# Kernel optimization log

Hardware: AMD Instinct MI355X
Metric: run time of the kernel (lower is better)

The kernel has to match this reference:

```python
"""Hybrid parallel-head-group backbone block for a latent diffusion / flow-matching generator.

Each layer: adaLN modulation -> RMSNorm -> one combined input projection whose columns feed three head groups
(multi-head latent attention with 2-D axial rotary key, 2-D neighbourhood attention with relative position bias,
Fourier token mixing) -> concatenation -> one output projection -> gated residual; then adaLN -> RMSNorm -> gated
MLP with centred depthwise convolution -> gated residual. Context tokens are an un-noised prefix processed by the
same weights (modulated by c_ctx), reading only context tokens; latent tokens read latent + context tokens.

Inputs: x (BATCH, SEQ, D_MODEL), c (BATCH, D_MODEL), ctx (BATCH, CTX_LEN, D_MODEL), c_ctx (D_MODEL,),
per-layer weights stacked on a leading DEPTH axis, g_final (D_MODEL,).
Output: latent stream (BATCH, SEQ, D_MODEL).
"""
import jax, jax.numpy as jnp
from jax import lax
import numpy as np

D_MODEL = 2048
BATCH = 4
SEQ = 4096
DEPTH = 2

GRID_W = 64
CTX_LEN = 256
EPS = 1e-6

MLA_HEADS = 8
MLA_NOPE = 128
MLA_ROPE = 64
MLA_V = 128
MLA_Q_RANK = 512
MLA_KV_RANK = 512
MLA_SCALE = (MLA_NOPE + MLA_ROPE) ** -0.5
ROPE_BASE = 10000.0

NA_HEADS = 4
NA_HEAD_DIM = 128
NA_KH = 8
NA_KW = 16
NA_SCALE = NA_HEAD_DIM ** -0.5

FN_GROUPS = 4
FN_CH = 128

MLA_WIDTH = MLA_HEADS * MLA_V
NA_WIDTH = NA_HEADS * NA_HEAD_DIM
FN_WIDTH = FN_GROUPS * FN_CH
MIX_WIDTH = MLA_WIDTH + NA_WIDTH + FN_WIDTH
IN_SPLITS = (MLA_Q_RANK, MLA_KV_RANK, MLA_ROPE, NA_WIDTH, NA_WIDTH, NA_WIDTH, FN_WIDTH)
IN_COLS = sum(IN_SPLITS)

D_FF = 5632
CONV_W = 3
Q_BLOCK = 128


def rmsnorm(x, g):
    xf = x.astype(jnp.float32)
    y = xf * lax.rsqrt(jnp.mean(xf * xf, axis=-1, keepdims=True) + EPS)
    return (y * g.astype(jnp.float32)).astype(x.dtype)


def split_columns(u):
    offs = np.cumsum(IN_SPLITS)[:-1].tolist()
    return jnp.split(u, offs, axis=-1)


def axial_angles(rows, cols):
    n = MLA_ROPE // 4
    freqs = ROPE_BASE ** (-jnp.arange(n, dtype=jnp.float32) / n)
    ang_r = rows.astype(jnp.float32)[:, None, None] * freqs
    ang_c = cols.astype(jnp.float32)[:, None, None] * freqs
    return ang_r, ang_c


def rotate(x, ang):
    n = x.shape[-1] // 2
    x1, x2 = x[..., :n], x[..., n:]
    cos, sin = jnp.cos(ang).astype(x.dtype), jnp.sin(ang).astype(x.dtype)
    return jnp.concatenate([x1 * cos - x2 * sin, x2 * cos + x1 * sin], axis=-1)


def axial_rope(x, ang_r, ang_c):
    h = x.shape[-1] // 2
    return jnp.concatenate([rotate(x[..., :h], ang_r), rotate(x[..., h:], ang_c)], axis=-1)


def mla_qkv(c_q, c_kv, k_r, g_q, w_uq, g_kv, w_ukv, angles):
    B, L, _ = c_q.shape
    q = (rmsnorm(c_q, g_q) @ w_uq).reshape(B, L, MLA_HEADS, MLA_NOPE + MLA_ROPE)
    kv = (rmsnorm(c_kv, g_kv) @ w_ukv).reshape(B, L, MLA_HEADS, MLA_NOPE + MLA_V)
    q_nope, q_rope = q[..., :MLA_NOPE], q[..., MLA_NOPE:]
    k_nope, v = kv[..., :MLA_NOPE], kv[..., MLA_NOPE:]
    k_rope = k_r[:, :, None, :]
    if angles is not None:
        q_rope = axial_rope(q_rope, *angles)
        k_rope = axial_rope(k_rope, *angles)
    q = jnp.concatenate([q_nope, q_rope], axis=-1)
    k = jnp.concatenate([k_nope, jnp.broadcast_to(k_rope, (B, L, MLA_HEADS, MLA_ROPE))], axis=-1)
    return q, k, v


def blocked_attention(q, k, v, scale):
    B, L, H, dq = q.shape
    dv = v.shape[-1]
    nb = L // Q_BLOCK
    qb = q.reshape(B, nb, Q_BLOCK, H, dq).transpose(1, 0, 2, 3, 4)

    def one_block(qi):
        s = jnp.einsum('bqhd,bkhd->bhqk', qi, k, preferred_element_type=jnp.float32) * scale
        p = jax.nn.softmax(s, axis=-1).astype(v.dtype)
        return jnp.einsum('bhqk,bkhd->bqhd', p, v)

    o = lax.map(one_block, qb)
    return o.transpose(1, 0, 2, 3, 4).reshape(B, L, H * dv)


def neighborhood_attention(q, k, v, k_ctx, v_ctx, rpb):
    B, S, H, d = q.shape
    rows = S // GRID_W
    kh = min(NA_KH, rows)
    qg = q.reshape(B, rows, GRID_W, H, d)
    kg = k.reshape(B, rows, GRID_W, H, d)
    vg = v.reshape(B, rows, GRID_W, H, d)
    w_idx = jnp.arange(GRID_W)
    col_start = jnp.clip(w_idx - NA_KW // 2, 0, GRID_W - NA_KW)
    col_idx = col_start[:, None] + jnp.arange(NA_KW)
    rel_col = col_idx - w_idx[:, None] + (NA_KW - 1)
    nwin = kh * NA_KW

    def one_row(r):
        rs = jnp.clip(r - kh // 2, 0, rows - kh)
        q_r = lax.dynamic_index_in_dim(qg, r, axis=1, keepdims=False)
        k_rows = lax.dynamic_slice_in_dim(kg, rs, kh, axis=1)
        v_rows = lax.dynamic_slice_in_dim(vg, rs, kh, axis=1)
        k_win = k_rows[:, :, col_idx]
        v_win = v_rows[:, :, col_idx]
        rel_row = rs + jnp.arange(kh) - r + (NA_KH - 1)
        bias = rpb[:, rel_row[None, :, None], rel_col[:, None, :]]
        s_win = jnp.einsum('bwhd,bawjhd->bhwaj', q_r, k_win, preferred_element_type=jnp.float32) * NA_SCALE
        s_win = s_win + bias.astype(jnp.float32)
        s_ctx = jnp.einsum('bwhd,bchd->bhwc', q_r, k_ctx, preferred_element_type=jnp.float32) * NA_SCALE
        s = jnp.concatenate([s_win.reshape(B, H, GRID_W, nwin), s_ctx], axis=-1)
        p = jax.nn.softmax(s, axis=-1).astype(v.dtype)
        p_win = p[..., :nwin].reshape(B, H, GRID_W, kh, NA_KW)
        p_ctx = p[..., nwin:]
        return (jnp.einsum('bhwaj,bawjhd->bwhd', p_win, v_win)
                + jnp.einsum('bhwc,bchd->bwhd', p_ctx, v_ctx))

    o = lax.map(one_row, jnp.arange(rows))
    return o.transpose(1, 0, 2, 3, 4).reshape(B, S, H * d)


def fourier_mix(f, w_fnet):
    B, L, _ = f.shape
    fg = f.reshape(B, L, FN_GROUPS, FN_CH).astype(jnp.float32)
    spec = jnp.fft.fft2(fg, axes=(1, 3), norm='ortho').real.astype(f.dtype)
    return jnp.einsum('blgc,gcd->blgd', spec, w_fnet).reshape(B, L, FN_WIDTH)


def conv_ffn(h, w_up, conv_w, conv_b, w_down):
    L = h.shape[1]
    u = h @ w_up
    up = jnp.pad(u, ((0, 0), (CONV_W // 2, CONV_W // 2), (0, 0)))
    u = sum(up[:, j:j + L] * conv_w[j] for j in range(CONV_W)) + conv_b
    gate, val = jnp.split(u, 2, axis=-1)
    return (jax.nn.silu(gate) * val) @ w_down


def heads(t, n_heads):
    B, L, _ = t.shape
    return t.reshape(B, L, n_heads, -1)


def setup_inputs(seed: int = 0) -> dict:
    key = jax.random.key(seed)
    ks = jax.random.split(key, 24)
    D = D_MODEL

    def nrm(k, shape, scale):
        return jax.random.normal(k, shape, jnp.float32) * scale

    return {
        'x': nrm(ks[0], (BATCH, SEQ, D), 1.0),
        'c': nrm(ks[1], (BATCH, D), 1.0),
        'ctx': nrm(ks[2], (BATCH, CTX_LEN, D), 1.0),
        'c_ctx': nrm(ks[3], (D,), 1.0),
        'w_mod': nrm(ks[4], (DEPTH, D, 6 * D), D ** -0.5),
        'b_mod': nrm(ks[5], (DEPTH, 6 * D), 0.02),
        'g_attn': 1.0 + nrm(ks[6], (DEPTH, D), 0.02),
        'g_ffn': 1.0 + nrm(ks[7], (DEPTH, D), 0.02),
        'w_in': nrm(ks[8], (DEPTH, D, IN_COLS), D ** -0.5),
        'g_q': 1.0 + nrm(ks[9], (DEPTH, MLA_Q_RANK), 0.02),
        'w_uq': nrm(ks[10], (DEPTH, MLA_Q_RANK, MLA_HEADS * (MLA_NOPE + MLA_ROPE)), MLA_Q_RANK ** -0.5),
        'g_kv': 1.0 + nrm(ks[11], (DEPTH, MLA_KV_RANK), 0.02),
        'w_ukv': nrm(ks[12], (DEPTH, MLA_KV_RANK, MLA_HEADS * (MLA_NOPE + MLA_V)), MLA_KV_RANK ** -0.5),
        'na_rpb': nrm(ks[13], (DEPTH, NA_HEADS, 2 * NA_KH - 1, 2 * NA_KW - 1), 0.1),
        'w_fnet': nrm(ks[14], (DEPTH, FN_GROUPS, FN_CH, FN_CH), FN_CH ** -0.5),
        'w_out': nrm(ks[15], (DEPTH, MIX_WIDTH, D), MIX_WIDTH ** -0.5),
        'w_up': nrm(ks[16], (DEPTH, D, 2 * D_FF), D ** -0.5),
        'conv_w': nrm(ks[17], (DEPTH, CONV_W, 2 * D_FF), CONV_W ** -0.5),
        'conv_b': nrm(ks[18], (DEPTH, 2 * D_FF), 0.02),
        'w_down': nrm(ks[19], (DEPTH, D_FF, D), D_FF ** -0.5),
        'g_final': 1.0 + nrm(ks[20], (D,), 0.02),
    }


def reference(x, c, ctx, c_ctx, w_mod, b_mod, g_attn, g_ffn, w_in, g_q, w_uq, g_kv, w_ukv,
              na_rpb, w_fnet, w_out, w_up, conv_w, conv_b, w_down, g_final):
    S = x.shape[1]
    pos = jnp.arange(S)
    angles = axial_angles(pos // GRID_W, pos % GRID_W)
    xc = ctx
    mod_in = jax.nn.silu(c)
    modc_in = jax.nn.silu(c_ctx)

    for l in range(DEPTH):
        ctx_out = l < DEPTH - 1
        sh1, sc1, gt1, sh2, sc2, gt2 = jnp.split((mod_in @ w_mod[l] + b_mod[l])[:, None, :], 6, axis=-1)
        csh1, csc1, cgt1, csh2, csc2, cgt2 = jnp.split(modc_in @ w_mod[l] + b_mod[l], 6, axis=-1)

        h = rmsnorm(x, g_attn[l]) * (1 + sc1) + sh1
        hc = rmsnorm(xc, g_attn[l]) * (1 + csc1) + csh1
        cq, ckv, kr, qn, kn, vn, f = split_columns(h @ w_in[l])
        cq_c, ckv_c, kr_c, qn_c, kn_c, vn_c, f_c = split_columns(hc @ w_in[l])

        q_m, k_m, v_m = mla_qkv(cq, ckv, kr, g_q[l], w_uq[l], g_kv[l], w_ukv[l], angles)
        q_mc, k_mc, v_mc = mla_qkv(cq_c, ckv_c, kr_c, g_q[l], w_uq[l], g_kv[l], w_ukv[l], None)
        o_mla = blocked_attention(q_m, jnp.concatenate([k_m, k_mc], axis=1),
                                  jnp.concatenate([v_m, v_mc], axis=1), MLA_SCALE)
        kn_c, vn_c = heads(kn_c, NA_HEADS), heads(vn_c, NA_HEADS)
        o_na = neighborhood_attention(heads(qn, NA_HEADS), heads(kn, NA_HEADS), heads(vn, NA_HEADS),
                                      kn_c, vn_c, na_rpb[l])
        o_fn = fourier_mix(f, w_fnet[l])
        x = x + gt1 * (jnp.concatenate([o_mla, o_na, o_fn], axis=-1) @ w_out[l])

        if ctx_out:
            o_mla_c = blocked_attention(q_mc, k_mc, v_mc, MLA_SCALE)
            o_na_c = blocked_attention(heads(qn_c, NA_HEADS), kn_c, vn_c, NA_SCALE)
            o_fn_c = fourier_mix(f_c, w_fnet[l])
            xc = xc + cgt1 * (jnp.concatenate([o_mla_c, o_na_c, o_fn_c], axis=-1) @ w_out[l])

        h2 = rmsnorm(x, g_ffn[l]) * (1 + sc2) + sh2
        x = x + gt2 * conv_ffn(h2, w_up[l], conv_w[l], conv_b[l], w_down[l])
        if ctx_out:
            h2c = rmsnorm(xc, g_ffn[l]) * (1 + csc2) + csh2
            xc = xc + cgt2 * conv_ffn(h2c, w_up[l], conv_w[l], conv_b[l], w_down[l])

    return rmsnorm(x, g_final)
```

## Files before the change

### kernel.hip

```cpp
#include <hip/hip_runtime.h>
#include <hip/hip_cooperative_groups.h>
#include <cstdio>
namespace cg = cooperative_groups;

#define LAS __attribute__((address_space(3)))
#define DI __device__ __forceinline__
typedef unsigned short bf16_t;
typedef short bf16x8 __attribute__((ext_vector_type(8)));
typedef short s16x4 __attribute__((ext_vector_type(4)));
typedef float f32x4 __attribute__((ext_vector_type(4)));
typedef float f32x2 __attribute__((ext_vector_type(2)));
typedef float f32x16 __attribute__((ext_vector_type(16)));
typedef unsigned u32x4 __attribute__((ext_vector_type(4)));
typedef unsigned u32x2 __attribute__((ext_vector_type(2)));
typedef __bf16 bfv2 __attribute__((ext_vector_type(2)));

constexpr int D = 2048, NB = 4, SEQ = 4096, CTXL = 256, ML = NB * SEQ, MC = NB * CTXL, MT = ML + MC;
constexpr int INC = 3136, UC = 3328;
constexpr int U_CQ = 0, U_CKV = 512, U_QN = 1024, U_KN = 1536, U_VN = 2048, U_F = 2560, U_KR = 3072;
constexpr int DFF = 5632, KEYS = SEQ + CTXL;
constexpr float EPS = 1e-6f, LOG2E = 1.4426950408889634f;
constexpr int NT = 512;
constexpr int LDS_BYTES = 136 * 1024;

// ... 205 lines not shown
    }
};
DI float row_rstd(const float* ssq, int row, int which) { const f32x4 a = *(const f32x4*)(ssq + (size_t)row * 16 + which * 8), b = *(const f32x4*)(ssq + (size_t)row * 16 + which * 8 + 4);
    const float s = ((a[0] + a[1]) + (a[2] + a[3])) + ((b[0] + b[1]) + (b[2] + b[3])); return __builtin_amdgcn_rsqf(s * (1.f / 512.f) + EPS); }
struct EpiQ {
    static constexpr bool PERM = true;
    bf16_t* Q; const float* ssq; const f32x2* rope; float scale;
    DI void operator()(AccRef acc, const Unit& u, int wr, int wc, int fr, int fq) const {
        const int rowb = u.pm * 256 + wr * 64 + fr;
#pragma unroll
        for (int ai = 0; ai < 2; ++ai)
#pragma unroll
            for (int m = 0; m < 4; ++m) { const int row = rowb + ai * 128 + m * 16; const float rs = row_rstd(ssq, row, 0) * scale;
#pragma unroll
                for (int bj = 0; bj < 2; ++bj) { const int c32 = 256 * u.pn + 128 * bj + 32 * wc; f32x4 v0 = acc[ai][bj][m][0] * rs, v1 = acc[ai][bj][m][1] * rs;
                    if (((c32 >> 6) % 3) == 2 && row < ML) rope8(v0, v1, row, (c32 >> 5) & 1, fq, fq * 16 + fr, rope);
                    *(u32x4*)(Q + (size_t)row * 1536 + c32 + 8 * fq) = pk8(v0, v1); } }
    }
};
struct EpiKV {
    static constexpr bool PERM = true;
    bf16_t* KN; bf16_t* VT; const float* ssq;
    DI void operator()(AccRef acc, const Unit& u, int wr, int wc, int fr, int fq) const {
        const int pn = u.pn, rowb = u.pm * 256 + wr * 64 + fr;
#pragma unroll
        for (int ai = 0; ai < 2; ++ai)
#pragma unroll
            for (int m = 0; m < 4; ++m) { const int row = rowb + ai * 128 + m * 16; const float rs = row_rstd(ssq, row, 1); int b, key; row_bk(row, b, key);
#pragma unroll
                for (int bj = 0; bj < 2; ++bj) {
                    if (pn < 4) { *(u32x4*)(KN + (size_t)row * 1024 + 256 * pn + 128 * bj + 32 * wc + 8 * fq) = pk8(acc[ai][bj][m][0] * rs, acc[ai][bj][m][1] * rs); }
                    else { const int h = 2 * (pn - 4) + bj;
#pragma unroll
                        for (int n = 0; n < 2; ++n) { bf16_t* dst = VT + ((size_t)((b * 8 + h) * 128 + 32 * wc + 8 * fq + 4 * n)) * KEYS + key;
#pragma unroll
                            for (int j = 0; j < 4; ++j) dst[(size_t)j * KEYS] = f2bf(acc[ai][bj][m][n][j] * rs); } } } }
    }
};
struct EpiY {
    static constexpr bool PERM = true;
    bf16_t* YT; bf16_t* YTc;
    DI void operator()(AccRef acc, const Unit& u, int wr, int wc, int fr, int fq) const {
        const int g = u.pm;
#pragma unroll
        for (int ai = 0; ai < 2; ++ai)
#pragma unroll
            for (int m = 0; m < 4; ++m) { const int d = 64 * wr + 16 * m + fr;
#pragma unroll
                for (int bj = 0; bj < 2; ++bj) { const int tok = 256 * u.pn + 128 * bj + 32 * wc + 8 * fq; const u32x4 w = pk8(acc[ai][bj][m][0], acc[ai][bj][m][1]);
                    if (tok < ML) { const int b = tok >> 12, l = tok & 4095; *(u32x4*)(YT + ((size_t)((b * 4 + g) * 128 + d)) * 8192 + ai * 4096 + l) = w; }
                    else { const int tc = tok - ML, b = tc >> 8, l = tc & 255; *(u32x4*)(YTc + ((size_t)((b * 4 + g) * 128 + d)) * 512 + ai * 256 + l) = w; } } }
    }
};
struct EpiF {
    static constexpr bool PERM = true;
    bf16_t* CAT; int ctx;
    DI void operator()(AccRef acc, const Unit& u, int wr, int wc, int fr, int fq) const {
        const int b = u.pn >> 1;
#pragma unroll
        for (int ai = 0; ai < 2; ++ai)
#pragma unroll
            for (int m = 0; m < 4; ++m) { const int lp = u.pm * 256 + 128 * ai + 64 * wr + 16 * m + fr; const int row = ctx ? (ML + b * 256 + lp) : (b * 4096 + lp);
#pragma unroll
                for (int bj = 0; bj < 2; ++bj) { const int g = 2 * (u.pn & 1) + bj;
                    *(u32x4*)(CAT + (size_t)row * D + 1536 + g * 128 + 32 * wc + 8 * fq) = pk8(acc[ai][bj][m][0], acc[ai][bj][m][1]); } }
    }
};
struct EpiRes {
    static constexpr bool PERM = false;
    const float* xl; const float* xc; float* out; const float* gate;
    DI void operator()(AccRef acc, const Unit& u, int wr, int wc, int fr, int fq) const {
        const int row0 = u.pm * 256; const int midx = row0 < ML ? (row0 >> 12) : 4;
        const float* src = row0 < ML ? xl : (xc - (size_t)ML * D);
        const float* gp = gate + (size_t)midx * 12288;
        const int col0 = u.pn * 256 + wc * 32 + 4 * fq;
        f32x4 gv[2][2];
#pragma unroll
        for (int bj = 0; bj < 2; ++bj)
#pragma unroll
            for (int n = 0; n < 2; ++n) gv[bj][n] = *(const f32x4*)(gp + col0 + bj * 128 + n * 16);
#pragma unroll
        for (int ai = 0; ai < 2; ++ai)
#pragma unroll
            for (int m = 0; m < 4; ++m) { const size_t off = (size_t)(row0 + wr * 64 + fr + ai * 128 + m * 16) * D + col0;
#pragma unroll
                for (int bj = 0; bj < 2; ++bj)
#pragma unroll
                    for (int n = 0; n < 2; ++n) { const f32x4 xv = *(const f32x4*)(src + off + bj * 128 + n * 16);
                        *(f32x4*)(out + off + bj * 128 + n * 16) = xv + gv[bj][n] * acc[ai][bj][m][n]; }
                asm volatile("" ::: "memory"); }
    }
};
DI float dpp_ror1(float v) { return __builtin_bit_cast(float, __builtin_amdgcn_update_dpp(0, __builtin_bit_cast(int, v), 0x121, 0xf, 0xf, false)); }
DI float dpp_ror15(float v) { return __builtin_bit_cast(float, __builtin_amdgcn_update_dpp(0, __builtin_bit_cast(int, v), 0x12f, 0xf, 0xf, false)); }
struct EpiConv {
    static constexpr bool PERM = true;
    bf16_t* ACT; const float* cw; const float* cb; int Mq;
    DI void operator()(AccRef acc, const Unit& u, int wr, int wc, int fr, int fq) const {
#pragma unroll
        for (int n = 0; n < 2; ++n) {
            const int cg_ = 128 * u.pn + 32 * wc + 8 * fq + 4 * n;
#pragma unroll
            for (int ai = 0; ai < 2; ++ai) {
                const int tok0 = 248 * u.pm - 1 + 62 * (2 * ai + wr);
                f32x4 o[4];
#pragma unroll
                for (int bj = 0; bj < 2; ++bj) {
                    f32x4 w[2][4];
#pragma unroll
                    for (int t = 0; t < 3; ++t) w[bj][t] = *(const f32x4*)(cw + (size_t)t * 2 * DFF + bj * DFF + cg_);
                    w[bj][3] = *(const f32x4*)(cb + bj * DFF + cg_);
#pragma unroll
                    for (int m = 0; m < 4; ++m) {
                        const int tok = tok0 + 16 * m + fr; const int msk = tok < ML ? 4095 : 255;
                        const bool hu = (tok & msk) != 0, hd = ((tok + 1) & msk) != 0;
                        f32x4 r = acc[ai][bj][m][n] * w[bj][1] + w[bj][3];
#pragma unroll
                        for (int j = 0; j < 4; ++j) {
                            const float su = (m > 0 && fr == 15) ? acc[ai][bj][(m + 3) & 3][n][j] : acc[ai][bj][m][n][j];
                            const float sd = (m < 3 && fr == 0) ? acc[ai][bj][(m + 1) & 3][n][j] : acc[ai][bj][m][n][j];
                            const float uu = dpp_ror1(su), dd = dpp_ror15(sd);
                            r[j] += hu ? uu * w[bj][0][j] : 0.f; r[j] += hd ? dd * w[bj][2][j] : 0.f; }
                        if (bj == 0) {
#pragma unroll
                            for (int j = 0; j < 4; ++j) o[m][j] = r[j] * __builtin_amdgcn_rcpf(1.f + __builtin_amdgcn_exp2f(-LOG2E * r[j]));
                        } else o[m] = o[m] * r;
                    }
                }
#pragma unroll
                for (int m = 0; m < 4; ++m) { const int li = 16 * m + fr, tok = tok0 + li;
                    if (li >= 1 && li <= 62 && tok < Mq) { u32x2 v; v.x = pk2(o[m][0], o[m][1]); v.y = pk2(o[m][2], o[m][3]);
                        *(u32x2*)(ACT + (size_t)tok * DFF + cg_) = v; } }
            }
        }
    }
};

struct Frame {
    LAS unsigned char* lds; unsigned char* ldsg; int tid, lane, wave, G, vcu;
    const Params& P; unsigned char* ws;
    DI const float* inp(int i) const { return P.in[i]; }
    DI int nrep(int d) const { int n = 1 + d; asm volatile("" : "+s"(n)); return n; }
    DI void refresh() { int t = threadIdx.x; asm volatile("" : "+v"(t)); tid = t; lane = t & 63; wave = __builtin_amdgcn_readfirstlane(t >> 6);
        unsigned char* w = P.ws; asm volatile("" : "+s"(w)); ws = w;
        int g = gridDim.x, bx = blockIdx.x; asm volatile("" : "+s"(g), "+s"(bx)); G = g; vcu = (g % 8 == 0) ? (bx % 8) * (g / 8) + bx / 8 : bx; }
};

DI void p_mod(const Frame& F) {
    float* sv = (float*)F.ldsg; float* red = sv + 5 * 2048;
    const float* c = F.inp(1); const float* cc = F.inp(3);
    for (int i = F.tid; i < 5 * 2048; i += NT) { const int r = i >> 11, k = i & 2047; const float v = r < 4 ? c[r * 2048 + k] : cc[k]; sv[i] = v / (1.f + __expf(-v)); }
    __syncthreads();
    float* mod = (float*)(F.ws + WS_MOD);
    for (int tile = F.vcu; tile < 384; tile += F.G) {
        const int l = tile / 192, colb = (tile % 192) * 64, cl = F.tid & 63, kg = F.tid >> 6;
        const float* w = F.inp(4) + (size_t)l * 2048 * 12288 + colb + cl;
        float a0 = 0.f, a1 = 0.f, a2 = 0.f, a3 = 0.f, a4 = 0.f;
#pragma unroll 8
        for (int k = kg * 256; k < kg * 256 + 256; ++k) { const float wv = w[(size_t)k * 12288]; a0 += sv[k] * wv; a1 += sv[2048 + k] * wv; a2 += sv[4096 + k] * wv; a3 += sv[6144 + k] * wv; a4 += sv[8192 + k] * wv; }
        float* rp = red + (kg * 64 + cl) * 5; rp[0] = a0; rp[1] = a1; rp[2] = a2; rp[3] = a3; rp[4] = a4;
        __syncthreads();
        if (F.tid < 320) { const int r = F.tid >> 6; float s = 0.f;
#pragma unroll
            for (int q = 0; q < 8; ++q) s += red[(q * 64 + cl) * 5 + r];
            mod[(size_t)(l * 5 + r) * 12288 + colb + cl] = s + F.inp(5)[l * 12288 + colb + cl]; }
        __syncthreads();
    }
}
template <class MapF>
DI void convT(const Frame& F, const float* src, int K, int Nsrc, bf16_t* dst, int Ndst, const float* kscale, MapF map) {
    float* ts = (float*)F.ldsg;
    const int ntn = Ndst / 64, ntiles = ntn * (K / 64);
    for (int t = F.vcu; t < ntiles; t += F.G) {
        const int n0 = (t % ntn) * 64, k0 = (t / ntn) * 64, sc = map(n0);
#pragma unroll
        for (int p = 0; p < 8; ++p) { const int kk = p * 8 + (F.tid >> 6), cc = F.tid & 63;
            float v = sc >= 0 ? src[(size_t)(k0 + kk) * Nsrc + sc + cc] : 0.f; if (kscale) v *= kscale[k0 + kk];
            ts[kk * 65 + cc] = v; }
        __syncthreads();
        { const int n = F.tid >> 3, kc = F.tid & 7; f32x4 a, b;
#pragma unroll
            for (int j = 0; j < 4; ++j) { a[j] = ts[(kc * 8 + j) * 65 + n]; b[j] = ts[(kc * 8 + 4 + j) * 65 + n]; }
            *(u32x4*)(dst + (size_t)(n0 + n) * K + k0 + kc * 8) = pk8(a, b); }
        __syncthreads();
    }
}
DI void p_tables(const Frame& F) {
    const int gt = F.vcu * NT + F.tid, gn = F.G * NT;
    f32x2* trig = (f32x2*)(F.ws + WS_TRIG); f32x2* rope = (f32x2*)(F.ws + WS_ROPE);
    for (int i = gt; i < 4096; i += gn) { f32x2 v; v.x = cospif((float)i / 2048.f); v.y = sinpif((float)i / 2048.f); trig[i] = v; }
    for (int i = gt; i < 1024; i += gn) { const int pos = i >> 4, k = i & 15; const float fr = powf(10000.f, -(float)k / 16.f); const float a = (float)pos * fr; f32x2 v; v.x = cosf(a); v.y = sinf(a); rope[i] = v; }
    bf16_t* dc = (bf16_t*)F.P.out + (size_t)4096 * 8192;
    for (int i = gt; i < 256 * 512; i += gn) { const int lp = i >> 9, c = i & 511, part = c >> 8, l = c & 255; const int idx = (lp * l) & 255;
        const float v = part ? -sinpif((float)idx / 128.f) : cospif((float)idx / 128.f); dc[i] = f2bf(v * (1.f / 16.f)); }
    if (gt < 32) ((unsigned*)(F.ws + WS_CTR))[gt] = 0u;
    if (F.tid == 0) *(float**)(F.ws + WS_CTR + 128) = F.P.out;
    bf16_t* wc = (bf16_t*)(F.ws + WS_WC); const float* wf = F.inp(14);
    for (int i = gt; i < 2 * 4 * 2 * 128 * 128; i += gn) {
        const int d = i & 127, c = (i >> 7) & 127, part = (i >> 14) & 1, g = (i >> 15) & 3, l = i >> 17;
        const float* wp = wf + ((size_t)(l * 4 + g) * 128) * 128 + d; float s = 0.f;
        for (int c2 = 0; c2 < 128; ++c2) { const int idx = (c * c2) & 127; const float tv = part ? sinpif((float)idx / 64.f) : cospif((float)idx / 64.f); s += tv * wp[(size_t)c2 * 128]; }
        s *= 0.08838834764831845f;
        bf16_t* row = wc + ((size_t)l * 1024 + (g * 2 + part) * 128 + d) * 512;
#pragma unroll
        for (int g2 = 0; g2 < 4; ++g2) row[g2 * 128 + c] = (g2 == g) ? f2bf(s) : (bf16_t)0;
    }
}
DI void p_convert(const Frame& F) {
#pragma unroll
    for (int l = 0; l < 2; ++l) {
        convT(F, F.inp(8) + (size_t)l * D * INC, D, INC, (bf16_t*)(F.ws + WS_WIN) + (size_t)l * UC * D, UC, nullptr,
              [](int n) { return n < 1024 ? n : (n < 3072 ? n + 64 : (n < 3136 ? n - 2048 : -1)); });
        convT(F, F.inp(10) + (size_t)l * 512 * 1536, 512, 1536, (bf16_t*)(F.ws + WS_WUQ) + (size_t)l * 1536 * 512, 1536, F.inp(9) + l * 512, [](int n) { return n; });
        convT(F, F.inp(12) + (size_t)l * 512 * 2048, 512, 2048, (bf16_t*)(F.ws + WS_WUKV) + (size_t)l * 2048 * 512, 2048, F.inp(11) + l * 512,
              [](int n) { const int which = n >> 10, h = (n >> 7) & 7, j = n & 127; return h * 256 + which * 128 + j; });
        convT(F, F.inp(15) + (size_t)l * D * D, D, D, (bf16_t*)(F.ws + WS_WOUT) + (size_t)l * D * D, D, nullptr, [](int n) { return n; });
        convT(F, F.inp(16) + (size_t)l * D * 2 * DFF, D, 2 * DFF, (bf16_t*)(F.ws + WS_WUP) + (size_t)l * 2 * DFF * D, 2 * DFF, nullptr,
              [](int n) { const int pn = n >> 8, bj = (n >> 7) & 1, q = n & 127; return bj * DFF + pn * 128 + q; });
        convT(F, F.inp(19) + (size_t)l * DFF * D, DFF, D, (bf16_t*)(F.ws + WS_WDN) + (size_t)l * D * DFF, D, nullptr, [](int n) { return n; });
    }
}
DI void p_dft(const Frame& F) {
    const f32x2* trig = (const f32x2*)(F.ws + WS_TRIG); bf16_t* dft = (bf16_t*)F.P.out;
    const int gt = F.vcu * NT + F.tid, gn = F.G * NT;
    for (int ch = gt; ch < 4096 * 1024; ch += gn) { const int lp = ch >> 10, c8 = ch & 1023, part = c8 >> 9, l0 = (c8 & 511) * 8; f32x4 a, b;
#pragma unroll
        for (int j = 0; j < 4; ++j) { const f32x2 t0 = trig[(lp * (l0 + j)) & 4095], t1 = trig[(lp * (l0 + 4 + j)) & 4095];
            a[j] = (part ? -t0.y : t0.x) * (1.f / 64.f); b[j] = (part ? -t1.y : t1.x) * (1.f / 64.f); }
        *(u32x4*)(dft + (size_t)lp * 8192 + part * 4096 + l0) = pk8(a, b); }
}

DI void norm_phase(const Frame& F, const float* xl, const float* xc, int M, const float* g, const float* modl, int sh_off, int sc_off, bf16_t* H, float* outf) {
    const int gw = F.vcu * 8 + F.wave, nw = F.G * 8;
    for (int row = gw; row < M; row += nw) {
        const float* xr = row < ML ? xl + (size_t)row * D : xc + (size_t)(row - ML) * D;
        f32x4 v[8]; float ss = 0.f;
#pragma unroll
        for (int i = 0; i < 4; ++i) { v[2 * i] = *(const f32x4*)(xr + i * 512 + F.lane * 8); v[2 * i + 1] = *(const f32x4*)(xr + i * 512 + F.lane * 8 + 4); ss += sq4(v[2 * i]) + sq4(v[2 * i + 1]); }
#pragma unroll
        for (int o = 32; o >= 1; o >>= 1) ss += shx(ss, o, F.lane);
        const float rs = __builtin_amdgcn_rsqf(ss * (1.f / 2048.f) + EPS);
        const int midx = row < ML ? (row >> 12) : 4;
#pragma unroll
        for (int i = 0; i < 4; ++i) { const int col = i * 512 + F.lane * 8;
            const f32x4 g0 = *(const f32x4*)(g + col), g1 = *(const f32x4*)(g + col + 4);
            if (outf) { *(f32x4*)(outf + (size_t)row * D + col) = v[2 * i] * rs * g0; *(f32x4*)(outf + (size_t)row * D + col + 4) = v[2 * i + 1] * rs * g1; }
            else { const float* mp = modl + (size_t)midx * 12288 + col;
                const f32x4 s0 = *(const f32x4*)(mp + sc_off), s1 = *(const f32x4*)(mp + sc_off + 4), h0 = *(const f32x4*)(mp + sh_off), h1 = *(const f32x4*)(mp + sh_off + 4);
                *(u32x4*)(H + (size_t)row * D + col) = pk8(v[2 * i] * rs * g0 * (1.f + s0) + h0, v[2 * i + 1] * rs * g1 * (1.f + s1) + h1); } }
    }
}

struct AttnItem {
    const bf16_t* q; const bf16_t* kn; const bf16_t* kr; const bf16_t* vt; bf16_t* o;
    int ldq, ldk, ldo, lat_row0, ctx_row0, t0, ntl, nctx, mode, r0, hn;
};
template <int DQ>
DI void attn_item(const Frame& F, const AttnItem& it, const float* rpb_lds) {
    constexpr int KP = DQ + 8, VP = 72, KS = DQ / 16;
    constexpr int KBYTES = 64 * KP * 2, VBYTES = 128 * VP * 2, BUF = KBYTES + VBYTES;
    LAS unsigned char* base = F.lds;
    int tid = threadIdx.x; asm volatile("" : "+v"(tid));
    const int lane = tid & 63, w = __builtin_amdgcn_readfirstlane(tid >> 6), qq = lane & 31, hh = lane >> 5;
    const int ntile = it.ntl + it.nctx;
    u32x4 rk[2], rr, rv[2];
    auto gload = [&](int ti) {
        int rowb, vcol;
        if (ti < it.ntl) { const int kt = it.t0 + ti; rowb = it.lat_row0 + kt * 64; vcol = kt * 64; } else { const int j = ti - it.ntl; rowb = it.ctx_row0 + j * 64; vcol = SEQ + j * 64; }
#pragma unroll
        for (int i = 0; i < 2; ++i) { const int id = tid + i * NT; rk[i] = *(const u32x4*)(it.kn + (size_t)(rowb + (id >> 4)) * it.ldk + (id & 15) * 8);
            rv[i] = *(const u32x4*)(it.vt + (size_t)(id >> 3) * KEYS + vcol + (id & 7) * 8); }
        if (DQ == 192) rr = *(const u32x4*)(it.kr + (size_t)(rowb + (tid >> 3)) * UC + (tid & 7) * 8);
    };
    auto lstore = [&](int buf) {
        LAS unsigned char* kb = base + buf * BUF; LAS unsigned char* vb = kb + KBYTES;
#pragma unroll
        for (int i = 0; i < 2; ++i) { const int id = tid + i * NT; *(LAS u32x4*)(kb + ((id >> 4) * KP + (id & 15) * 8) * 2) = rk[i];
            *(LAS u32x4*)(vb + ((id >> 3) * VP + (id & 7) * 8) * 2) = rv[i]; }
        if (DQ == 192) *(LAS u32x4*)(kb + ((tid >> 3) * KP + 128 + (tid & 7) * 8) * 2) = rr;
    };
    bf16x8 qf[KS];
    { const bf16_t* qp = it.q + (size_t)(32 * w + qq) * it.ldq + 8 * hh;
#pragma unroll
        for (int ks = 0; ks < KS; ++ks) qf[ks] = *(const bf16x8*)(qp + 16 * ks); }
    f32x16 o[4];
#pragma unroll
    for (int db = 0; db < 4; ++db)
#pragma unroll
        for (int i = 0; i < 16; ++i) o[db][i] = 0.f;
    float mrun = -INFINITY, lrun = 0.f;
    const int r = it.r0 + (w >> 1), wq = 32 * (w & 1) + qq;
    const int rs = min(max(r - 4, 0), 56), cs = min(max(wq - 8, 0), 48);

    __syncthreads();
    gload(0); lstore(0);
    if (ntile > 1) gload(1);
    __syncthreads();
    for (int ti = 0; ti < ntile; ++ti) {
        const int buf = ti & 1;
        const bool lat = ti < it.ntl; const int krow = it.t0 + ti;
        const bool active = !(it.mode == 1 && lat && (krow < rs || krow > rs + 7));
        if (active) {
            LAS unsigned char* kb = base + buf * BUF; LAS unsigned char* vb = kb + KBYTES;
            f32x16 s[2];
#pragma unroll
            for (int blk = 0; blk < 2; ++blk) {
#pragma unroll
                for (int i = 0; i < 16; ++i) s[blk][i] = 0.f;
#pragma unroll
                for (int ks = 0; ks < KS; ++ks) { const bf16x8 a = *(const LAS bf16x8*)(kb + ((32 * blk + qq) * KP + 16 * ks + 8 * hh) * 2);
                    s[blk] = __builtin_amdgcn_mfma_f32_32x32x16_bf16(a, qf[ks], s[blk], 0, 0, 0); }
            }
            if (it.mode == 1 && lat) {
                const float* bp = rpb_lds + it.hn * 465 + (krow - r + 7) * 31 - wq + 15;
#pragma unroll
                for (int blk = 0; blk < 2; ++blk)
#pragma unroll
                    for (int i = 0; i < 16; ++i) { const int kc = 32 * blk + (i & 3) + 8 * (i >> 2) + 4 * hh; const bool ok = kc >= cs && kc < cs + 16;
                        const int kcc = ok ? kc : cs; s[blk][i] = ok ? s[blk][i] + bp[kcc] : -INFINITY; }
            }
            float mx = s[0][0];
#pragma unroll
            for (int blk = 0; blk < 2; ++blk)
#pragma unroll
                for (int i = 0; i < 16; ++i) mx = fmaxf(mx, s[blk][i]);
            mx = fmaxf(mx, shx(mx, 32, lane));
            const float mnew = fmaxf(mrun, mx), alpha = __builtin_amdgcn_exp2f(mrun - mnew);
            mrun = mnew;
            float ps = 0.f;
#pragma unroll
            for (int blk = 0; blk < 2; ++blk)
#pragma unroll
                for (int i = 0; i < 16; ++i) { const float p = __builtin_amdgcn_exp2f(s[blk][i] - mnew); s[blk][i] = p; ps += p; }
            lrun = lrun * alpha + ps;
            if (__builtin_amdgcn_ballot_w64(alpha != 1.f) != 0ull) {
#pragma unroll
                for (int db = 0; db < 4; ++db)
#pragma unroll
                    for (int i = 0; i < 16; ++i) o[db][i] *= alpha;
            }
#pragma unroll
            for (int blk = 0; blk < 2; ++blk)
#pragma unroll
                for (int s2 = 0; s2 < 2; ++s2) {
                    u32x4 pw; pw.x = pk2(s[blk][8 * s2], s[blk][8 * s2 + 1]); pw.y = pk2(s[blk][8 * s2 + 2], s[blk][8 * s2 + 3]);
                    pw.z = pk2(s[blk][8 * s2 + 4], s[blk][8 * s2 + 5]); pw.w = pk2(s[blk][8 * s2 + 6], s[blk][8 * s2 + 7]);
                    const bf16x8 pf = __builtin_bit_cast(bf16x8, pw);
#pragma unroll
                    for (int db = 0; db < 4; ++db) { LAS unsigned char* vp = vb + ((32 * db + qq) * VP + 32 * blk + 16 * s2 + 4 * hh) * 2;
                        const u32x2 v0 = *(const LAS u32x2*)vp, v1 = *(const LAS u32x2*)(vp + 16);
                        u32x4 vv; vv.x = v0.x; vv.y = v0.y; vv.z = v1.x; vv.w = v1.y;
                        o[db] = __builtin_amdgcn_mfma_f32_32x32x16_bf16(__builtin_bit_cast(bf16x8, vv), pf, o[db], 0, 0, 0); }
                }
        }
        if (ti + 1 < ntile) lstore(buf ^ 1);
        if (ti + 2 < ntile) gload(ti + 2);
        __syncthreads();
    }
    const float lt = lrun + shx(lrun, 32, lane), inv = 1.f / lt;
    bf16_t* op = it.o + (size_t)(32 * w + qq) * it.ldo + 4 * hh;
#pragma unroll
    for (int db = 0; db < 4; ++db)
#pragma unroll
        for (int ig = 0; ig < 4; ++ig) { u32x2 v; v.x = pk2(o[db][4 * ig] * inv, o[db][4 * ig + 1] * inv); v.y = pk2(o[db][4 * ig + 2] * inv, o[db][4 * ig + 3] * inv);
            *(u32x2*)(op + 32 * db + 8 * ig) = v; }
}

DI void mixer_attention(const Frame& F, int layer, int cidx) {
    const int nitems = layer == 0 ? 816 : 768;
    bf16_t* U = (bf16_t*)(F.ws + WS_U); bf16_t* Q = (bf16_t*)(F.ws + WS_Q); bf16_t* KN = (bf16_t*)(F.ws + WS_KN);
    bf16_t* VT = (bf16_t*)(F.ws + WS_VT); bf16_t* VNT = (bf16_t*)(F.ws + WS_VNT); bf16_t* CAT = (bf16_t*)(F.ws + WS_CAT);
    unsigned* ctr = (unsigned*)(F.ws + WS_CTR) + cidx;
    float* rpb = (float*)(F.ldsg + 100 * 1024);
    volatile int* slot = (volatile int*)(F.ldsg + 100 * 1024 + 8192);
    __syncthreads();
    for (int i = F.tid; i < 4 * 465; i += NT) rpb[i] = F.inp(13)[layer * 4 * 465 + i] * LOG2E;
    for (;;) {
        __syncthreads();
        if (F.tid == 0) *slot = (int)atomicAdd(ctr, 1u);
        __syncthreads();
        const int idx = *slot;
        if (idx >= nitems) break;
        AttnItem it; it.kr = nullptr; it.mode = 0; it.r0 = 0; it.hn = 0; it.nctx = 4;
        if (idx < 512 || (idx >= 768 && idx < 800)) {
            int b, h, row0;
            if (idx < 512) { b = idx >> 7; h = (idx >> 4) & 7; row0 = b * 4096 + (idx & 15) * 256; it.t0 = 0; it.ntl = 64; }
            else { const int j = idx - 768; b = j >> 3; h = j & 7; row0 = ML + b * 256; it.t0 = 0; it.ntl = 0; }
            it.q = Q + (size_t)row0 * 1536 + h * 192; it.ldq = 1536;
            it.kn = KN + h * 128; it.ldk = 1024; it.kr = U + U_KR;
            it.vt = VT + (size_t)(b * 8 + h) * 128 * KEYS;
            it.o = CAT + (size_t)row0 * D + h * 128; it.ldo = D;
            it.lat_row0 = b * 4096; it.ctx_row0 = ML + b * 256;
            attn_item<192>(F, it, rpb);
        } else {
            int b, hn, row0;
            if (idx < 768) { const int j = idx - 512; b = j >> 6; hn = (j >> 4) & 3; const int R = j & 15; row0 = b * 4096 + R * 256;
                const int rlo = max(4 * R - 4, 0), rhi = min(max(4 * R - 1, 0), 56) + 7; it.t0 = rlo; it.ntl = rhi - rlo + 1; it.mode = 1; it.r0 = 4 * R; it.hn = hn; }
            else { const int j = idx - 800; b = j >> 2; hn = j & 3; row0 = ML + b * 256; it.t0 = 0; it.ntl = 0; }
            it.q = U + (size_t)row0 * UC + U_QN + hn * 128; it.ldq = UC;
            it.kn = U + U_KN + hn * 128; it.ldk = UC;
            it.vt = VNT + (size_t)(b * 4 + hn) * 128 * KEYS;
            it.o = CAT + (size_t)row0 * D + 1024 + hn * 128; it.ldo = D;
            it.lat_row0 = b * 4096; it.ctx_row0 = ML + b * 256;
            attn_item<128>(F, it, rpb);
        }
    }
}

#ifndef PHMASK
#define PHMASK 0x7ff
#endif
#define PH(k) (((PHMASK) >> (k)) & 1)
#ifndef DUPMASK
#define DUPMASK 0x000
#endif
#define REP(k) for (int rep_ = 0, nrep_ = F.nrep((DUPMASK >> (k)) & 1); rep_ < nrep_; ++rep_)
#define Hbuf ((bf16_t*)(F.ws + WS_H))
#define H (Hbuf + D)
#define X ((float*)(F.ws + WS_X))
#define U ((bf16_t*)(F.ws + WS_U))
#define SSQ ((float*)(F.ws + WS_SSQ))
#define CAT ((bf16_t*)(F.ws + WS_CAT))
#define mod ((const float*)(F.ws + WS_MOD))
#define rope ((const f32x2*)(F.ws + WS_ROPE))
#define GSYNC() do { grid.sync(); F.refresh(); } while (0)
DI void layer_body(Frame& F, cg::grid_group& grid, const int l) {
        const int Mq = l == 0 ? MT : ML;
#define modl (mod + (size_t)l * 5 * 12288)
#define xl (l == 0 ? F.inp(0) : (const float*)X)
#define xc (l == 0 ? F.inp(2) : (const float*)(X + (size_t)ML * D))
        REP(1) {
        if (PH(1)) norm_phase(F, xl, xc, MT, F.inp(6) + l * D, modl, 0, 2048, H, nullptr);
        GSYNC(); }
        REP(2) {
        { pg8::Gemm g{H, (const bf16_t*)(F.ws + WS_WIN) + (size_t)l * UC * D, D, D, D, 0};
          pg8::Sched S; S.init(MT / 256, UC / 256, F.G, F.vcu, 0);
          EpiU E{U, SSQ, (bf16_t*)(F.ws + WS_VNT), rope, 0.08838834764831845f * LOG2E};
          if (PH(2)) pg8::gemm_phase(F.lds, g, S, E); }
        GSYNC(); }
        REP(3) {
        { int start = 0;
          { pg8::Gemm g{U + U_CQ, (const bf16_t*)(F.ws + WS_WUQ) + (size_t)l * 1536 * 512, UC, 512, 512, 0};
            pg8::Sched S; S.init(Mq / 256, 6, F.G, F.vcu, start); start += (Mq / 256) * 6;
            EpiQ E{(bf16_t*)(F.ws + WS_Q), SSQ, rope, 0.07216878364870323f * LOG2E};
            if (PH(3)) pg8::gemm_phase(F.lds, g, S, E); }
          { pg8::Gemm g{U + U_CKV, (const bf16_t*)(F.ws + WS_WUKV) + (size_t)l * 2048 * 512, UC, 512, 512, 0};
            pg8::Sched S; S.init(MT / 256, 8, F.G, F.vcu, start); start += (MT / 256) * 8;
            EpiKV E{(bf16_t*)(F.ws + WS_KN), (bf16_t*)(F.ws + WS_VT), SSQ};
            if (PH(4)) pg8::gemm_phase(F.lds, g, S, E); }
          { pg8::Gemm g{(const bf16_t*)(F.ws + WS_WC) + (size_t)l * 1024 * 512, U + U_F, 512, UC, 512, 0};
            pg8::Sched S; S.init(4, Mq / 256, F.G, F.vcu, start);
            EpiY E{(bf16_t*)(F.ws + WS_YT), (bf16_t*)(F.ws + WS_YTC)};
            if (PH(5)) pg8::gemm_phase(F.lds, g, S, E); } }
        GSYNC(); }
        REP(7) {
        if (F.vcu < 128 || (l == 0 && F.vcu < 136)) {
            const bool cx = F.vcu >= 128; const int ld = cx ? 512 : 8192;
            const bf16_t* dftp = *(const bf16_t* const*)(F.ws + WS_CTR + 128);
            pg8::Gemm g{dftp + (cx ? (size_t)4096 * 8192 : (size_t)0), (const bf16_t*)(F.ws + (cx ? WS_YTC : WS_YT)), ld, ld, ld, 0};
            pg8::OneUnit S; S.u.pm = cx ? 0 : (F.vcu & 15); S.u.pn = cx ? (F.vcu - 128) : (F.vcu >> 4); S.has = true;
            EpiF E{CAT, cx ? 1 : 0}; if (PH(6)) pg8::gemm_phase(F.lds, g, S, E); }
        if (PH(7)) mixer_attention(F, l, l + 2 * rep_);
        GSYNC(); }
        REP(8) {
        { pg8::Gemm g{CAT, (const bf16_t*)(F.ws + WS_WOUT) + (size_t)l * D * D, D, D, D, 0};
          pg8::Sched S; S.init(Mq / 256, 8, F.G, F.vcu, 0);
          EpiRes E{xl, xc, X, modl + 4096};
          if (PH(8)) pg8::gemm_phase(F.lds, g, S, E); }
        GSYNC(); }
        REP(4) {
        if (PH(1)) norm_phase(F, X, X + (size_t)ML * D, Mq, F.inp(7) + l * D, modl, 6144, 8192, H, nullptr);
        GSYNC(); }
        REP(10) {
        { pg8::Gemm g{Hbuf, (const bf16_t*)(F.ws + WS_WUP) + (size_t)l * 2 * DFF * D, D, D, D, 1};
          pg8::Sched S; S.init((Mq + 247) / 248, 44, F.G, F.vcu, 0);
          EpiConv E{(bf16_t*)(F.ws + WS_ACT), F.inp(17) + (size_t)l * 3 * 2 * DFF, F.inp(18) + (size_t)l * 2 * DFF, Mq};
          if (PH(10)) pg8::gemm_phase(F.lds, g, S, E); }
        GSYNC(); }
        { pg8::Gemm g{(const bf16_t*)(F.ws + WS_ACT), (const bf16_t*)(F.ws + WS_WDN) + (size_t)l * D * DFF, DFF, DFF, DFF, 0};
          pg8::Sched S; S.init(Mq / 256, 8, F.G, F.vcu, 0);
          EpiRes E{X, X + (size_t)ML * D, X, modl + 10240};
          if (PH(9)) pg8::gemm_phase(F.lds, g, S, E); }
        GSYNC();

}

__global__ void __launch_bounds__(NT) fwd_megakernel(Params p) {
    extern __shared__ __attribute__((aligned(16))) unsigned char lds_raw[];
    cg::grid_group grid = cg::this_grid();
    const int tid_ = threadIdx.x, G_ = gridDim.x, bx_ = blockIdx.x;
    Frame F{(LAS unsigned char*)lds_raw, lds_raw, tid_, tid_ & 63, __builtin_amdgcn_readfirstlane(tid_ >> 6), G_, (G_ % 8 == 0) ? (bx_ % 8) * (G_ / 8) + bx_ / 8 : bx_, p, p.ws};
    REP(0) { if (PH(0)) { p_mod(F);
    p_tables(F);
    p_convert(F); }
    GSYNC(); }
    if (PH(0)) p_dft(F);

    for (int l = 0; l < 2; ++l) layer_body(F, grid, l);
    if (PH(1)) norm_phase(F, X, X, ML, F.inp(20), nullptr, 0, 0, nullptr, p.out);
}
#undef Hbuf
#undef H
#undef X
#undef U
#undef SSQ
#undef CAT
#undef mod
#undef rope
#undef modl
#undef xl
#undef xc


extern "C" void kernel_launch(void* const* d_in, const int* in_sizes, int n_in, void* d_out, int out_size, void* d_ws, size_t ws_size, hipStream_t stream) {
    static int grid_blocks = 0;
    if (!grid_blocks) {
        int dev = 0, cus = 0, per_cu = 0;
        hipGetDevice(&dev);
        hipDeviceGetAttribute(&cus, hipDeviceAttributeMultiprocessorCount, dev);
        hipFuncSetAttribute((const void*)fwd_megakernel, hipFuncAttributeMaxDynamicSharedMemorySize, LDS_BYTES);
        hipOccupancyMaxActiveBlocksPerMultiprocessor(&per_cu, (const void*)fwd_megakernel, NT, LDS_BYTES);
        if (per_cu < 1) { fprintf(stderr, "occupancy query says %d blocks/CU\n", per_cu); per_cu = 1; }
        grid_blocks = cus;
        if (ws_size < WS_END) fprintf(stderr, "workspace too small: %zu < %zu\n", ws_size, (size_t)WS_END);
    }
    Params p{};
    for (int i = 0; i < 21; ++i) p.in[i] = (const float*)d_in[i];
    p.out = (float*)d_out; p.ws = (unsigned char*)d_ws;
    void* args[] = {&p};
    hipError_t e = hipLaunchCooperativeKernel((const void*)fwd_megakernel, dim3(grid_blocks), dim3(NT), args, LDS_BYTES, stream);
    if (e != hipSuccess) fprintf(stderr, "cooperative launch failed: %s (grid %d)\n", hipGetErrorString(e), grid_blocks);
}
```

Measured before the change: 6.250 ms.

## Pipeline weight conversion, move trig tables to LDS, retile modulation GEMV

```diff
diff --git a/kernel.hip b/kernel.hip
--- a/kernel.hip
+++ b/kernel.hip
@@ -381,82 +381,109 @@
     for (int i = F.tid; i < 5 * 2048; i += NT) { const int r = i >> 11, k = i & 2047; const float v = r < 4 ? c[r * 2048 + k] : cc[k]; sv[i] = v / (1.f + __expf(-v)); }
     __syncthreads();
     float* mod = (float*)(F.ws + WS_MOD);
-    for (int tile = F.vcu; tile < 384; tile += F.G) {
-        const int l = tile / 192, colb = (tile % 192) * 64, cl = F.tid & 63, kg = F.tid >> 6;
+    for (int tile = F.vcu; tile < 768; tile += F.G) {
+        const int l = tile / 384, colb = (tile % 384) * 32, cl = F.tid & 31, kg = F.tid >> 5;
         const float* w = F.inp(4) + (size_t)l * 2048 * 12288 + colb + cl;
         float a0 = 0.f, a1 = 0.f, a2 = 0.f, a3 = 0.f, a4 = 0.f;
-#pragma unroll 8
-        for (int k = kg * 256; k < kg * 256 + 256; ++k) { const float wv = w[(size_t)k * 12288]; a0 += sv[k] * wv; a1 += sv[2048 + k] * wv; a2 += sv[4096 + k] * wv; a3 += sv[6144 + k] * wv; a4 += sv[8192 + k] * wv; }
-        float* rp = red + (kg * 64 + cl) * 5; rp[0] = a0; rp[1] = a1; rp[2] = a2; rp[3] = a3; rp[4] = a4;
+#pragma unroll 16
+        for (int k = kg * 128; k < kg * 128 + 128; ++k) { const float wv = __builtin_nontemporal_load(w + (size_t)k * 12288); a0 += sv[k] * wv; a1 += sv[2048 + k] * wv; a2 += sv[4096 + k] * wv; a3 += sv[6144 + k] * wv; a4 += sv[8192 + k] * wv; }
+        float* rp = red + (kg * 32 + cl) * 5; rp[0] = a0; rp[1] = a1; rp[2] = a2; rp[3] = a3; rp[4] = a4;
         __syncthreads();
-        if (F.tid < 320) { const int r = F.tid >> 6; float s = 0.f;
-#pragma unroll
-            for (int q = 0; q < 8; ++q) s += red[(q * 64 + cl) * 5 + r];
+        if (F.tid < 160) { const int r = F.tid >> 5; float s = 0.f;
+#pragma unroll
+            for (int q = 0; q < 16; ++q) s += red[(q * 32 + cl) * 5 + r];
             mod[(size_t)(l * 5 + r) * 12288 + colb + cl] = s + F.inp(5)[l * 12288 + colb + cl]; }
         __syncthreads();
     }
 }
-template <class MapF>
-DI void convT(const Frame& F, const float* src, int K, int Nsrc, bf16_t* dst, int Ndst, const float* kscale, MapF map) {
-    float* ts = (float*)F.ldsg;
-    const int ntn = Ndst / 64, ntiles = ntn * (K / 64);
-    for (int t = F.vcu; t < ntiles; t += F.G) {
-        const int n0 = (t % ntn) * 64, k0 = (t / ntn) * 64, sc = map(n0);
-#pragma unroll
-        for (int p = 0; p < 8; ++p) { const int kk = p * 8 + (F.tid >> 6), cc = F.tid & 63;
-            float v = sc >= 0 ? src[(size_t)(k0 + kk) * Nsrc + sc + cc] : 0.f; if (kscale) v *= kscale[k0 + kk];
-            ts[kk * 65 + cc] = v; }
-        __syncthreads();
-        { const int n = F.tid >> 3, kc = F.tid & 7; f32x4 a, b;
-#pragma unroll
-            for (int j = 0; j < 4; ++j) { a[j] = ts[(kc * 8 + j) * 65 + n]; b[j] = ts[(kc * 8 + 4 + j) * 65 + n]; }
-            *(u32x4*)(dst + (size_t)(n0 + n) * K + k0 + kc * 8) = pk8(a, b); }
-        __syncthreads();
-    }
-}
 DI void p_tables(const Frame& F) {
     const int gt = F.vcu * NT + F.tid, gn = F.G * NT;
-    f32x2* trig = (f32x2*)(F.ws + WS_TRIG); f32x2* rope = (f32x2*)(F.ws + WS_ROPE);
-    for (int i = gt; i < 4096; i += gn) { f32x2 v; v.x = cospif((float)i / 2048.f); v.y = sinpif((float)i / 2048.f); trig[i] = v; }
+    f32x2* t4096 = (f32x2*)F.ldsg;
+    __syncthreads();
+    for (int i = F.tid; i < 4096; i += NT) { f32x2 v; v.x = cospif((float)i / 2048.f); v.y = sinpif((float)i / 2048.f); t4096[i] = v; }
+    __syncthreads();
+    f32x2* rope = (f32x2*)(F.ws + WS_ROPE);
     for (int i = gt; i < 1024; i += gn) { const int pos = i >> 4, k = i & 15; const float fr = powf(10000.f, -(float)k / 16.f); const float a = (float)pos * fr; f32x2 v; v.x = cosf(a); v.y = sinf(a); rope[i] = v; }
-    bf16_t* dc = (bf16_t*)F.P.out + (size_t)4096 * 8192;
-    for (int i = gt; i < 256 * 512; i += gn) { const int lp = i >> 9, c = i & 511, part = c >> 8, l = c & 255; const int idx = (lp * l) & 255;
-        const float v = part ? -sinpif((float)idx / 128.f) : cospif((float)idx / 128.f); dc[i] = f2bf(v * (1.f / 16.f)); }
     if (gt < 32) ((unsigned*)(F.ws + WS_CTR))[gt] = 0u;
     if (F.tid == 0) *(float**)(F.ws + WS_CTR + 128) = F.P.out;
+    bf16_t* dc = (bf16_t*)F.P.out + (size_t)4096 * 8192;
+    for (int i = gt; i < 256 * 512; i += gn) { const int lp = i >> 9, cc = i & 511, part = cc >> 8, l = cc & 255; const f32x2 t = t4096[((lp * l) & 255) * 16];
+        dc[i] = f2bf((part ? -t.y : t.x) * (1.f / 16.f)); }
     bf16_t* wc = (bf16_t*)(F.ws + WS_WC); const float* wf = F.inp(14);
     for (int i = gt; i < 2 * 4 * 2 * 128 * 128; i += gn) {
-        const int d = i & 127, c = (i >> 7) & 127, part = (i >> 14) & 1, g = (i >> 15) & 3, l = i >> 17;
-        const float* wp = wf + ((size_t)(l * 4 + g) * 128) * 128 + d; float s = 0.f;
-        for (int c2 = 0; c2 < 128; ++c2) { const int idx = (c * c2) & 127; const float tv = part ? sinpif((float)idx / 64.f) : cospif((float)idx / 64.f); s += tv * wp[(size_t)c2 * 128]; }
-        s *= 0.08838834764831845f;
+        const int d = i & 127, cch = (i >> 7) & 127, part = (i >> 14) & 1, g = (i >> 15) & 3, l = i >> 17;
+        const float* wp = wf + ((size_t)(l * 4 + g) * 128) * 128 + d; float sacc = 0.f;
+        for (int c2 = 0; c2 < 128; ++c2) { const f32x2 t = t4096[((cch * c2) & 127) * 32]; sacc += (part ? t.y : t.x) * wp[(size_t)c2 * 128]; }
+        sacc *= 0.08838834764831845f;
         bf16_t* row = wc + ((size_t)l * 1024 + (g * 2 + part) * 128 + d) * 512;
 #pragma unroll
-        for (int g2 = 0; g2 < 4; ++g2) row[g2 * 128 + c] = (g2 == g) ? f2bf(s) : (bf16_t)0;
-    }
-}
-DI void p_convert(const Frame& F) {
-#pragma unroll
-    for (int l = 0; l < 2; ++l) {
-        convT(F, F.inp(8) + (size_t)l * D * INC, D, INC, (bf16_t*)(F.ws + WS_WIN) + (size_t)l * UC * D, UC, nullptr,
-              [](int n) { return n < 1024 ? n : (n < 3072 ? n + 64 : (n < 3136 ? n - 2048 : -1)); });
-        convT(F, F.inp(10) + (size_t)l * 512 * 1536, 512, 1536, (bf16_t*)(F.ws + WS_WUQ) + (size_t)l * 1536 * 512, 1536, F.inp(9) + l * 512, [](int n) { return n; });
-        convT(F, F.inp(12) + (size_t)l * 512 * 2048, 512, 2048, (bf16_t*)(F.ws + WS_WUKV) + (size_t)l * 2048 * 512, 2048, F.inp(11) + l * 512,
-              [](int n) { const int which = n >> 10, h = (n >> 7) & 7, j = n & 127; return h * 256 + which * 128 + j; });
-        convT(F, F.inp(15) + (size_t)l * D * D, D, D, (bf16_t*)(F.ws + WS_WOUT) + (size_t)l * D * D, D, nullptr, [](int n) { return n; });
-        convT(F, F.inp(16) + (size_t)l * D * 2 * DFF, D, 2 * DFF, (bf16_t*)(F.ws + WS_WUP) + (size_t)l * 2 * DFF * D, 2 * DFF, nullptr,
-              [](int n) { const int pn = n >> 8, bj = (n >> 7) & 1, q = n & 127; return bj * DFF + pn * 128 + q; });
-        convT(F, F.inp(19) + (size_t)l * DFF * D, DFF, D, (bf16_t*)(F.ws + WS_WDN) + (size_t)l * D * DFF, D, nullptr, [](int n) { return n; });
-    }
-}
-DI void p_dft(const Frame& F) {
-    const f32x2* trig = (const f32x2*)(F.ws + WS_TRIG); bf16_t* dft = (bf16_t*)F.P.out;
-    const int gt = F.vcu * NT + F.tid, gn = F.G * NT;
+        for (int g2 = 0; g2 < 4; ++g2) row[g2 * 128 + cch] = (g2 == g) ? f2bf(sacc) : (bf16_t)0;
+    }
+    bf16_t* dft = (bf16_t*)F.P.out;
     for (int ch = gt; ch < 4096 * 1024; ch += gn) { const int lp = ch >> 10, c8 = ch & 1023, part = c8 >> 9, l0 = (c8 & 511) * 8; f32x4 a, b;
 #pragma unroll
-        for (int j = 0; j < 4; ++j) { const f32x2 t0 = trig[(lp * (l0 + j)) & 4095], t1 = trig[(lp * (l0 + 4 + j)) & 4095];
+        for (int j = 0; j < 4; ++j) { const f32x2 t0 = t4096[(lp * (l0 + j)) & 4095], t1 = t4096[(lp * (l0 + 4 + j)) & 4095];
             a[j] = (part ? -t0.y : t0.x) * (1.f / 64.f); b[j] = (part ? -t1.y : t1.x) * (1.f / 64.f); }
         *(u32x4*)(dft + (size_t)lp * 8192 + part * 4096 + l0) = pk8(a, b); }
+    __syncthreads();
+}
+struct CvDesc { const float* src; const float* kscale; bf16_t* dst; int K, Nsrc, Ndst, mapid, ntiles; };
+DI int cv_map(int mapid, int n) {
+    if (mapid == 1) return n < 1024 ? n : (n < 3072 ? n + 64 : (n < 3136 ? n - 2048 : -1));
+    if (mapid == 2) { const int which = n >> 10, h = (n >> 7) & 7, j = n & 127; return h * 256 + which * 128 + j; }
+    if (mapid == 3) { const int pn = n >> 8, bj = (n >> 7) & 1, q = n & 127; return bj * DFF + pn * 128 + q; }
+    return n;
+}
+DI CvDesc cv_desc(const Frame& F, int m) {
+    const int l = m / 6, j = m % 6; CvDesc d; d.kscale = nullptr; d.mapid = 0;
+    if (j == 0) { d.src = F.inp(8) + (size_t)l * D * INC; d.K = D; d.Nsrc = INC; d.dst = (bf16_t*)(F.ws + WS_WIN) + (size_t)l * UC * D; d.Ndst = UC; d.mapid = 1; }
+    else if (j == 1) { d.src = F.inp(10) + (size_t)l * 512 * 1536; d.K = 512; d.Nsrc = 1536; d.dst = (bf16_t*)(F.ws + WS_WUQ) + (size_t)l * 1536 * 512; d.Ndst = 1536; d.kscale = F.inp(9) + l * 512; }
+    else if (j == 2) { d.src = F.inp(12) + (size_t)l * 512 * 2048; d.K = 512; d.Nsrc = 2048; d.dst = (bf16_t*)(F.ws + WS_WUKV) + (size_t)l * 2048 * 512; d.Ndst = 2048; d.kscale = F.inp(11) + l * 512; d.mapid = 2; }
+    else if (j == 3) { d.src = F.inp(15) + (size_t)l * D * D; d.K = D; d.Nsrc = D; d.dst = (bf16_t*)(F.ws + WS_WOUT) + (size_t)l * D * D; d.Ndst = D; }
+    else if (j == 4) { d.src = F.inp(16) + (size_t)l * D * 2 * DFF; d.K = D; d.Nsrc = 2 * DFF; d.dst = (bf16_t*)(F.ws + WS_WUP) + (size_t)l * 2 * DFF * D; d.Ndst = 2 * DFF; d.mapid = 3; }
+    else { d.src = F.inp(19) + (size_t)l * DFF * D; d.K = DFF; d.Nsrc = D; d.dst = (bf16_t*)(F.ws + WS_WDN) + (size_t)l * D * DFF; d.Ndst = D; }
+    d.ntiles = (d.Ndst / 128) * (d.K / 64); return d;
+}
+struct CvTile { const float* src; const float* kscale; bf16_t* dst; int K, Nsrc, sc0, sc1, n0, k0; bool ok; };
+DI CvTile cv_tile(const Frame& F, int t) {
+    CvTile r; r.ok = false;
+    for (int m = 0; m < 12; ++m) { const CvDesc d = cv_desc(F, m);
+        if (t < d.ntiles) { const int ntn = d.Ndst / 128; r.n0 = (t % ntn) * 128; r.k0 = (t / ntn) * 64; r.src = d.src; r.kscale = d.kscale; r.dst = d.dst; r.K = d.K; r.Nsrc = d.Nsrc;
+            r.sc0 = cv_map(d.mapid, r.n0); r.sc1 = cv_map(d.mapid, r.n0 + 64); r.ok = true; return r; }
+        t -= d.ntiles; }
+    return r;
+}
+DI void cv_load(const Frame& F, const CvTile& t, f32x4 (&r)[4]) {
+#pragma unroll
+    for (int h = 0; h < 2; ++h) { const int sc = h ? t.sc1 : t.sc0;
+#pragma unroll
+        for (int p = 0; p < 2; ++p) { const int kk = p * 32 + (F.tid >> 4);
+            f32x4 v = {0.f, 0.f, 0.f, 0.f};
+            if (sc >= 0) { v = __builtin_nontemporal_load((const f32x4*)(t.src + (size_t)(t.k0 + kk) * t.Nsrc + sc + (F.tid & 15) * 4)); if (t.kscale) v *= t.kscale[t.k0 + kk]; }
+            r[h * 2 + p] = v; } }
+}
+DI void p_convert(const Frame& F) {
+    float* ts = (float*)F.ldsg;
+    int t = F.vcu; CvTile cur = cv_tile(F, t); f32x4 r[4]; int buf = 0;
+    if (cur.ok) cv_load(F, cur, r);
+    while (cur.ok) {
+        float* tb = ts + buf * (2 * 64 * 65);
+#pragma unroll
+        for (int h = 0; h < 2; ++h)
+#pragma unroll
+            for (int p = 0; p < 2; ++p) { const int kk = p * 32 + (F.tid >> 4); float* q = tb + h * (64 * 65) + kk * 65 + (F.tid & 15) * 4;
+                q[0] = r[h * 2 + p][0]; q[1] = r[h * 2 + p][1]; q[2] = r[h * 2 + p][2]; q[3] = r[h * 2 + p][3]; }
+        __syncthreads();
+        const CvTile nxt = cv_tile(F, t + F.G);
+        if (nxt.ok) cv_load(F, nxt, r);
+#pragma unroll
+        for (int h = 0; h < 2; ++h) { const int n = F.tid >> 3, kc = F.tid & 7; const float* q = tb + h * (64 * 65) + n; f32x4 a, b;
+#pragma unroll
+            for (int j = 0; j < 4; ++j) { a[j] = q[(kc * 8 + j) * 65]; b[j] = q[(kc * 8 + 4 + j) * 65]; }
+            *(u32x4*)(cur.dst + (size_t)(cur.n0 + h * 64 + n) * cur.K + cur.k0 + kc * 8) = pk8(a, b); }
+        buf ^= 1; t += F.G; cur = nxt;
+    }
+    __syncthreads();
 }
 
 DI void norm_phase(const Frame& F, const float* xl, const float* xc, int M, const float* g, const float* modl, int sh_off, int sc_off, bf16_t* H, float* outf) {
@@ -723,7 +750,6 @@
     p_tables(F);
     p_convert(F); }
     GSYNC(); }
-    if (PH(0)) p_dft(F);
 
     for (int l = 0; l < 2; ++l) layer_body(F, grid, l);
     if (PH(1)) norm_phase(F, X, X, ML, F.inp(20), nullptr, 0, 0, nullptr, p.out);
```

After: 5.991 ms. 1.04x faster.
